# Kernel tuning notes

Hardware: AMD Instinct MI355X
Metric: run time of the kernel (lower is better)

The kernel has to match this reference:

```python
"""Hybrid decoder layer: parallel head groups (RG-LRU | Mamba-2 SSD) + PEER channel mixer.

Input  x: (BATCH, SEQ, D_MODEL) float32.
Output  : (BATCH, SEQ, D_MODEL) = final RMSNorm of the residual stream after DEPTH layers.
Each layer:
  h = RMSNorm(x); p = h @ W_in (one combined projection, columns partitioned among head groups)
  group A (RG-LRU, 16 heads): conv4 -> block-diagonal gates -> linear recurrence (lax.scan) * gelu(gate)
  group B (Mamba-2 SSD, 16 heads, 2 B/C groups): conv4 on x/B/C -> silu -> chunked SSD scan + D skip
                            -> RMSNorm(y * silu(z))
  x = x + concat(A, B) @ W_out
  x = x + PEER(RMSNorm(x))   (8 retrieval heads, product keys, 128^2 single-neuron experts)
"""
import math
import jax, jax.numpy as jnp
from jax import lax
import numpy as np

D_MODEL = 2048
BATCH = 8
SEQ = 2048
DEPTH = 1

D_MIX = D_MODEL
CONV_WIDTH = 4
LRU_WIDTH = D_MIX // 2
LRU_HEADS = 16
LRU_HEAD_DIM = LRU_WIDTH // LRU_HEADS
LRU_C = 8.0
SSD_WIDTH = D_MIX - LRU_WIDTH
SSD_HEAD_DIM = 64
SSD_HEADS = SSD_WIDTH // SSD_HEAD_DIM
SSD_GROUPS = 2
SSD_STATE = 128
SSD_CHUNK = 128
SSD_CONV_DIM = SSD_WIDTH + 2 * SSD_GROUPS * SSD_STATE
IN_SPLITS = (LRU_WIDTH, LRU_WIDTH, SSD_WIDTH, SSD_CONV_DIM, SSD_HEADS)
IN_PROJ_DIM = sum(IN_SPLITS)
PEER_HEADS = 8
PEER_N_KEYS = 128
PEER_N_EXPERTS = PEER_N_KEYS * PEER_N_KEYS
PEER_QUERY_DIM = 256
PEER_HALF = PEER_QUERY_DIM // 2
PEER_TOPK = 16
PEER_TOKEN_BLOCK = 128
EPS = 1e-6


def rmsnorm(x, w):
    xf = x.astype(jnp.float32)
    y = xf * lax.rsqrt(jnp.mean(xf * xf, axis=-1, keepdims=True) + EPS)
    return (y * w.astype(jnp.float32)).astype(x.dtype)


def causal_depthwise_conv(x, w, b):
    c = x.shape[-1]
    y = lax.conv_general_dilated(
        x, w[:, None, :].astype(x.dtype), window_strides=(1,),
        padding=[(CONV_WIDTH - 1, 0)], dimension_numbers=('NWC', 'WIO', 'NWC'),
        feature_group_count=c)
    return y + b.astype(x.dtype)


def rglru(xb, wa, ba, wx, bx, lam):
    bsz, s, w = xb.shape
    xh = xb.reshape(bsz, s, LRU_HEADS, LRU_HEAD_DIM)
    r = jax.nn.sigmoid((jnp.einsum('bshi,hij->bshj', xh, wa).reshape(bsz, s, w) + ba).astype(jnp.float32))
    i = jax.nn.sigmoid((jnp.einsum('bshi,hij->bshj', xh, wx).reshape(bsz, s, w) + bx).astype(jnp.float32))
    log_a = -LRU_C * r * jax.nn.softplus(-lam.astype(jnp.float32))
    a = jnp.exp(log_a)
    b = jnp.sqrt(-jnp.expm1(2.0 * log_a)) * (i * xb.astype(jnp.float32))

    def step(h, ab):
        a_t, b_t = ab
        h = a_t * h + b_t
        return h, h

    _, hs = lax.scan(step, jnp.zeros((bsz, w), jnp.float32),
                     (a.transpose(1, 0, 2), b.transpose(1, 0, 2)))
    return hs.transpose(1, 0, 2).astype(xb.dtype)


def segsum(x):
    t = x.shape[-1]
    xx = jnp.broadcast_to(x[..., None], x.shape + (t,))
    xx = jnp.where(jnp.tril(jnp.ones((t, t), bool), -1), xx, 0.0)
    ss = jnp.cumsum(xx, axis=-2)
    return jnp.where(jnp.tril(jnp.ones((t, t), bool), 0), ss, -jnp.inf)


def ssd_chunked(x, dt, a, bm, cm):
    bsz, s, h, p = x.shape
    nc = s // SSD_CHUNK
    rep = h // SSD_GROUPS
    bh = jnp.repeat(bm, rep, axis=2).reshape(bsz, nc, SSD_CHUNK, h, SSD_STATE)
    ch = jnp.repeat(cm, rep, axis=2).reshape(bsz, nc, SSD_CHUNK, h, SSD_STATE)
    xc = (x * dt[..., None]).reshape(bsz, nc, SSD_CHUNK, h, p)
    adt = (a * dt).reshape(bsz, nc, SSD_CHUNK, h).transpose(0, 3, 1, 2)
    a_cs = jnp.cumsum(adt, axis=-1)
    lmat = jnp.exp(segsum(adt))
    scores = jnp.einsum('bclhn,bcshn->bhcls', ch, bh) * lmat
    y_diag = jnp.einsum('bhcls,bcshp->bclhp', scores, xc)
    decay_states = jnp.exp(a_cs[..., -1:] - a_cs)
    states = jnp.einsum('bclhn,bhcl,bclhp->bchpn', bh, decay_states, xc)
    states = jnp.concatenate([jnp.zeros_like(states[:, :1]), states], axis=1)
    chunk_decay = jnp.exp(segsum(jnp.pad(a_cs[..., -1], ((0, 0), (0, 0), (1, 0)))))
    states = jnp.einsum('bhzc,bchpn->bzhpn', chunk_decay, states)[:, :-1]
    y_off = jnp.einsum('bclhn,bchpn,bhcl->bclhp', ch, states, jnp.exp(a_cs))
    return (y_diag + y_off).reshape(bsz, s, h, p)


def peer(h, wq, sub_keys, u, v):
    bsz, s, d = h.shape
    q = (h @ wq).astype(jnp.float32).reshape(bsz, s, PEER_HEADS, 2, PEER_HALF)
    sc = jnp.einsum('bshkd,hknd->bshkn', q, sub_keys.astype(jnp.float32))
    s1, i1 = lax.top_k(sc[..., 0, :], PEER_TOPK)
    s2, i2 = lax.top_k(sc[..., 1, :], PEER_TOPK)
    cand_s = (s1[..., :, None] + s2[..., None, :]).reshape(bsz, s, PEER_HEADS, PEER_TOPK * PEER_TOPK)
    cand_i = (i1[..., :, None] * PEER_N_KEYS + i2[..., None, :]).reshape(bsz, s, PEER_HEADS, PEER_TOPK * PEER_TOPK)
    top_s, top_pos = lax.top_k(cand_s, PEER_TOPK)
    idx = jnp.take_along_axis(cand_i, top_pos, axis=-1)
    g = jax.nn.softmax(top_s, axis=-1)
    n_blocks = (bsz * s) // PEER_TOKEN_BLOCK
    hb = h.reshape(n_blocks, PEER_TOKEN_BLOCK, d)
    ib = idx.reshape(n_blocks, PEER_TOKEN_BLOCK, PEER_HEADS * PEER_TOPK)
    gb = g.astype(h.dtype).reshape(n_blocks, PEER_TOKEN_BLOCK, PEER_HEADS * PEER_TOPK)

    def block(args):
        hx, ix, gx = args
        u_sel = jnp.take(u, ix, axis=0)
        act = jax.nn.gelu(jnp.einsum('tkd,td->tk', u_sel, hx))
        v_sel = jnp.take(v, ix, axis=0)
        return jnp.einsum('tk,tkd->td', gx * act, v_sel)

    out = lax.map(block, (hb, ib, gb))
    return out.reshape(bsz, s, d)


def setup_inputs(seed: int = 0) -> dict:
    key = jax.random.key(seed)
    ks = jax.random.split(key, 32)
    f32 = jnp.float32

    def nrm(k, shape, scale):
        return jax.random.normal(k, shape, f32) * scale

    def gain(k, shape):
        return 1.0 + 0.02 * jax.random.normal(k, shape, f32)

    a8 = jax.random.uniform(ks[10], (DEPTH, LRU_WIDTH), f32, 0.9, 0.999)
    sig = a8 ** (1.0 / LRU_C)
    lru_lambda = jnp.log(sig) - jnp.log1p(-sig)
    dt0 = jnp.exp(jax.random.uniform(ks[13], (DEPTH, SSD_HEADS), f32, math.log(1e-3), math.log(1e-1)))
    ssd_dt_bias = dt0 + jnp.log(-jnp.expm1(-dt0))
    ssd_a_log = jnp.log(jax.random.uniform(ks[14], (DEPTH, SSD_HEADS), f32, 1.0, 16.0))
    return {
        'x': nrm(ks[0], (BATCH, SEQ, D_MODEL), 1.0),
        'norm_mix_w': gain(ks[1], (DEPTH, D_MODEL)),
        'w_in': nrm(ks[2], (DEPTH, D_MODEL, IN_PROJ_DIM), D_MODEL ** -0.5),
        'lru_conv_w': nrm(ks[3], (DEPTH, CONV_WIDTH, LRU_WIDTH), CONV_WIDTH ** -0.5),
        'lru_conv_b': nrm(ks[4], (DEPTH, LRU_WIDTH), 0.02),
        'lru_wa': nrm(ks[5], (DEPTH, LRU_HEADS, LRU_HEAD_DIM, LRU_HEAD_DIM), LRU_HEAD_DIM ** -0.5),
        'lru_ba': nrm(ks[6], (DEPTH, LRU_WIDTH), 0.02),
        'lru_wx': nrm(ks[7], (DEPTH, LRU_HEADS, LRU_HEAD_DIM, LRU_HEAD_DIM), LRU_HEAD_DIM ** -0.5),
        'lru_bx': nrm(ks[8], (DEPTH, LRU_WIDTH), 0.02),
        'lru_lambda': lru_lambda,
        'ssd_conv_w': nrm(ks[11], (DEPTH, CONV_WIDTH, SSD_CONV_DIM), CONV_WIDTH ** -0.5),
        'ssd_conv_b': nrm(ks[12], (DEPTH, SSD_CONV_DIM), 0.02),
        'ssd_dt_bias': ssd_dt_bias,
        'ssd_a_log': ssd_a_log,
        'ssd_d': gain(ks[15], (DEPTH, SSD_HEADS)),
        'ssd_norm_w': gain(ks[16], (DEPTH, SSD_WIDTH)),
        'w_out': nrm(ks[17], (DEPTH, D_MIX, D_MODEL), D_MIX ** -0.5),
        'norm_ffn_w': gain(ks[18], (DEPTH, D_MODEL)),
        'peer_wq': nrm(ks[19], (DEPTH, D_MODEL, PEER_HEADS * PEER_QUERY_DIM), D_MODEL ** -0.5),
        'peer_sub_keys': nrm(ks[20], (DEPTH, PEER_HEADS, 2, PEER_N_KEYS, PEER_HALF), PEER_HALF ** -0.5),
        'peer_u': nrm(ks[21], (DEPTH, PEER_N_EXPERTS, D_MODEL), D_MODEL ** -0.5),
        'peer_v': nrm(ks[22], (DEPTH, PEER_N_EXPERTS, D_MODEL), 0.1),
        'norm_final_w': gain(ks[23], (D_MODEL,)),
    }


def reference(x, norm_mix_w, w_in, lru_conv_w, lru_conv_b, lru_wa, lru_ba, lru_wx, lru_bx,
              lru_lambda, ssd_conv_w, ssd_conv_b, ssd_dt_bias, ssd_a_log, ssd_d, ssd_norm_w,
              w_out, norm_ffn_w, peer_wq, peer_sub_keys, peer_u, peer_v, norm_final_w):
    bsz, s, _ = x.shape
    split_at = [int(v) for v in np.cumsum(IN_SPLITS)[:-1]]
    for l in range(DEPTH):
        h = rmsnorm(x, norm_mix_w[l])
        proj = h @ w_in[l]
        lru_x, lru_gate, ssd_z, ssd_xbc, ssd_dt = jnp.split(proj, split_at, axis=-1)
        xl = causal_depthwise_conv(lru_x, lru_conv_w[l], lru_conv_b[l])
        y_lru = rglru(xl, lru_wa[l], lru_ba[l], lru_wx[l], lru_bx[l], lru_lambda[l]) * jax.nn.gelu(lru_gate)
        xbc = jax.nn.silu(causal_depthwise_conv(ssd_xbc, ssd_conv_w[l], ssd_conv_b[l]))
        xs, bm, cm = jnp.split(xbc, [SSD_WIDTH, SSD_WIDTH + SSD_GROUPS * SSD_STATE], axis=-1)
        xs_h = xs.astype(jnp.float32).reshape(bsz, s, SSD_HEADS, SSD_HEAD_DIM)
        dt = jax.nn.softplus(ssd_dt.astype(jnp.float32) + ssd_dt_bias[l].astype(jnp.float32))
        a = -jnp.exp(ssd_a_log[l].astype(jnp.float32))
        y = ssd_chunked(xs_h, dt, a,
                        bm.astype(jnp.float32).reshape(bsz, s, SSD_GROUPS, SSD_STATE),
                        cm.astype(jnp.float32).reshape(bsz, s, SSD_GROUPS, SSD_STATE))
        y = y + ssd_d[l].astype(jnp.float32)[:, None] * xs_h
        y = y.reshape(bsz, s, SSD_WIDTH).astype(x.dtype)
        y_ssd = rmsnorm(y * jax.nn.silu(ssd_z), ssd_norm_w[l])
        x = x + jnp.concatenate([y_lru, y_ssd], axis=-1) @ w_out[l]
        h = rmsnorm(x, norm_ffn_w[l])
        x = x + peer(h, peer_wq[l], peer_sub_keys[l], peer_u[l], peer_v[l])
    return rmsnorm(x, norm_final_w)
```

## Files before the change

kernel.hip:

```cpp
#include <hip/hip_runtime.h>
#include <hip/hip_cooperative_groups.h>
#include <cstdio>
namespace cg = cooperative_groups;

#ifndef DBL_PHASE
#define DBL_PHASE -1
#endif
#ifndef SINGLE_LAUNCH
#define SINGLE_LAUNCH 1
#endif

typedef unsigned short bf16_t;
typedef short bf16x8 __attribute__((ext_vector_type(8)));
typedef float f32x4 __attribute__((ext_vector_type(4)));
typedef unsigned u32x4 __attribute__((ext_vector_type(4)));
typedef unsigned u32x2 __attribute__((ext_vector_type(2)));
typedef __bf16 bf2_t __attribute__((ext_vector_type(2)));

#define T_TOK 16384
#define DM 2048
#define LDP 4736
#define NPAD1 4864
#define NTHR 512
#define HTHR 256
// ... 61 lines not shown
}
__device__ __forceinline__ float softplus_(float x) { return fmaxf(x, 0.f) + log1pf(__expf(-fabsf(x))); }
__device__ __forceinline__ f32x4 mfma16(bf16x8 a, bf16x8 b, f32x4 c) {
  return __builtin_amdgcn_mfma_f32_16x16x32_bf16(a, b, c, 0, 0, 0);
}
__device__ __forceinline__ bf16x8 as_frag(u32x4 v) { return __builtin_bit_cast(bf16x8, v); }
__device__ __forceinline__ int sw256(int row, int chunk) { return row * 256 + ((chunk ^ (row & 15)) << 4); }
__device__ __forceinline__ int sw128(int row, int chunk) { return row * 128 + ((chunk ^ ((row >> 1) & 7)) << 4); }

__device__ __forceinline__ bf16_t* sinb_ptr(unsigned char* ws, int b, int c, int hh) {
  return (bf16_t*)(ws + (b < 4 ? OFF_SINB_LO : OFF_SINB_HI)) + (size_t)(((b & 3) * 16 + c) * 16 + hh) * 8192;
}
__device__ __forceinline__ float rs_from_ssq2(const float* ssq2, int row) {
  const f32x4* pp = (const f32x4*)(ssq2 + (size_t)row * 32);
  float s = 0.f;
#pragma unroll
  for (int i = 0; i < 8; ++i) { f32x4 v = pp[i]; s += v[0] + v[1] + v[2] + v[3]; }
  return rsqrtf(s * (1.f / 2048.f) + EPSV);
}
__device__ __forceinline__ float rs_from_ssq(const float* ssq, int row) {
  const f32x4* pp = (const f32x4*)(ssq + (size_t)row * 16);
  float s = 0.f;
#pragma unroll
  for (int i = 0; i < 4; ++i) { f32x4 v = pp[i]; s += v[0] + v[1] + v[2] + v[3]; }
  return rsqrtf(s * (1.f / 1024.f) + EPSV);
}

__device__ void transpose_tile(const float* __restrict__ src, int ld_src, int r0, int c0, int c_valid,
                               bf16_t* __restrict__ dst, int ld_dst, const float* __restrict__ scale, int scale_from,
                               float* tile, bool valid) {
  const int tid = threadIdx.x & 255;
  {
    const int j = tid & 63, i0 = tid >> 6;
#pragma unroll 4
    for (int ii = 0; ii < 16; ++ii) {
      const int i = i0 + 4 * ii;
      float v = 0.f;
      if (valid && c0 + j < c_valid) {
        v = src[(size_t)(r0 + i) * ld_src + c0 + j];
        if (scale != nullptr && (r0 + i) >= scale_from) v *= scale[r0 + i - scale_from];
      }
      tile[i * 65 + j] = v;
    }
  }
  __syncthreads();
  {
    const int i = tid & 63, j0 = tid >> 6;
#pragma unroll 4
    for (int jj = 0; jj < 16; ++jj) {
      const int j = j0 + 4 * jj;
      if (valid) dst[(size_t)(c0 + j) * ld_dst + r0 + i] = (bf16_t)(pk2(tile[i * 65 + j], 0.f) & 0xffffu);
    }
  }
  __syncthreads();
}

__device__ void phase_prep(const Params& p, unsigned char* smem) {
  const int tid = threadIdx.x, lane = tid & 63, wid = tid >> 6, hb = tid >> 8;
  unsigned char* ws = p.ws;
  bf16_t* xb = (bf16_t*)(ws + OFF_XB);
  float* rs1 = (float*)(ws + OFF_RS1);
  for (int t = blockIdx.x * 8 + wid; t < T_TOK; t += gridDim.x * 8) {
    const float* xr = p.x + (size_t)t * DM;
    bf16_t* xo = xb + (size_t)t * DM;
    float ss = 0.f;
#pragma unroll
    for (int c = 0; c < 8; ++c) {
      f32x4 v = *(const f32x4*)(xr + c * 256 + lane * 4);
      ss += v[0] * v[0] + v[1] * v[1] + v[2] * v[2] + v[3] * v[3];
      u32x2 o = {pk2(v[0], v[1]), pk2(v[2], v[3])};
      *(u32x2*)(xo + c * 256 + lane * 4) = o;
    }
    ss = wave_sum(ss);
    if (lane == 0) rs1[t] = rsqrtf(ss * (1.f / 2048.f) + EPSV);
  }
  float* tile = (float*)(smem + hb * SMEM_HALF);
  const int NT_WIN = 32 * 76, NT_SQ = 32 * 32;
  const int total = NT_WIN + 2 * NT_SQ + 32;
  for (int u0 = blockIdx.x * 2; u0 < total; u0 += gridDim.x * 2) {
    const bool valid = (u0 + hb) < total;
    const int u = valid ? (u0 + hb) : u0;
    if (u < NT_WIN) {
      const int ri = u & 31, cj = u >> 5;
      transpose_tile(p.w_in, 4624, ri * 64, cj * 64, 4624, (bf16_t*)(ws + OFF_WINT), 2048, p.norm_mix_w, 0, tile, valid);
// ... 243 lines not shown
  o[0] = b0[0]; o[1] = b0[1]; o[2] = b0[2]; o[3] = b0[3];
  o[4] = b1[0]; o[5] = b1[1]; o[6] = b1[2]; o[7] = b1[3];
#pragma unroll
  for (int k = 0; k < 4; ++k) {
    if (tt_in_seq - 3 + k >= 0) {
      u32x4 v = *(const u32x4*)(proj + (size_t)(t - 3 + k) * LDP + col);
      f32x4 w0 = *(const f32x4*)(cw + k * ld_w + ch), w1 = *(const f32x4*)(cw + k * ld_w + ch + 4);
      o[0] += w0[0] * bflo(v[0]); o[1] += w0[1] * bfhi(v[0]);
      o[2] += w0[2] * bflo(v[1]); o[3] += w0[3] * bfhi(v[1]);
      o[4] += w1[0] * bflo(v[2]); o[5] += w1[1] * bfhi(v[2]);
      o[6] += w1[2] * bflo(v[3]); o[7] += w1[3] * bfhi(v[3]);
    }
  }
}
__device__ __forceinline__ void conv4(const bf16_t* __restrict__ proj, int t, int tt_in_seq, int col,
                                      const float* __restrict__ cw, int ld_w, const float* __restrict__ cb, int ch,
                                      float* o) {
  f32x4 b0 = *(const f32x4*)(cb + ch);
  o[0] = b0[0]; o[1] = b0[1]; o[2] = b0[2]; o[3] = b0[3];
#pragma unroll
  for (int k = 0; k < 4; ++k) {
    if (tt_in_seq - 3 + k >= 0) {
      u32x2 v = *(const u32x2*)(proj + (size_t)(t - 3 + k) * LDP + col);
      f32x4 w0 = *(const f32x4*)(cw + k * ld_w + ch);
      o[0] += w0[0] * bflo(v[0]); o[1] += w0[1] * bfhi(v[0]);
      o[2] += w0[2] * bflo(v[1]); o[3] += w0[3] * bfhi(v[1]);
    }
  }
}
__device__ __forceinline__ bf16x8 cfrag(const Params& p, const bf16_t* proj, int t, int tseq, int g, int n8) {
  const bf16_t* cact = (const bf16_t*)(p.ws + OFF_CACT);
  return as_frag(*(const u32x4*)(cact + (size_t)t * 256 + g * 128 + n8));
}
__device__ void conv_prepass(const Params& p) {
  unsigned char* ws = p.ws;
  const bf16_t* proj = (const bf16_t*)(ws + OFF_PROJ);
  bf16_t* xact = (bf16_t*)(ws + OFF_XACT);
  bf16_t* bact = (bf16_t*)(ws + OFF_BACT);
  bf16_t* cact = (bf16_t*)(ws + OFF_CACT);
  for (int i = blockIdx.x * NTHR + threadIdx.x; i < T_TOK * 192; i += gridDim.x * NTHR) {
    const int t = i / 192, ch = (i - t * 192) * 8;
    float o[8];
    conv8(proj, t, t & 2047, 3072 + ch, p.ssd_conv_w, 1536, p.ssd_conv_b, ch, o);
#pragma unroll
    for (int e = 0; e < 8; ++e) o[e] = silu_(o[e]);
    u32x4 r = {pk2(o[0], o[1]), pk2(o[2], o[3]), pk2(o[4], o[5]), pk2(o[6], o[7])};
    bf16_t* dst = ch < 1024 ? xact + (size_t)t * 1024 + ch : (ch < 1280 ? bact + (size_t)t * 256 + (ch - 1024) : cact + (size_t)t * 256 + (ch - 1280));
    *(u32x4*)dst = r;
  }
}

__device__ void lru_local_unit(const Params& p, unsigned char* smem, int unit) {
  const int tid = threadIdx.x & 255, lane = tid & 63, wid = tid >> 6, l15 = lane & 15, q4 = lane >> 4;
  const int hh = unit & 15, c = (unit >> 4) & 15, b = unit >> 8;
  const int t0 = b * 2048 + c * 128, ch0 = hh * 64;
  unsigned char* ws = p.ws;
  const bf16_t* proj = (const bf16_t*)(ws + OFF_PROJ);
  float* R1 = (float*)smem;
  float* R2 = (float*)(smem + 33536);
  float* R3 = (float*)(smem + 33536 + 32768);
#pragma unroll 11
  for (int e = tid; e < 131 * 64; e += HTHR) {
    const int r = e >> 6, j = e & 63, tt = r - 3;
    float v = 0.f;
    if (c * 128 + tt >= 0) v = bf2f(proj[(size_t)(t0 + tt) * LDP + ch0 + j]);
    R1[e] = v;
  }
  __syncthreads();
  {
    const int j = tid & 63;
    const float cb = p.lru_conv_b[ch0 + j];
    const float w0 = p.lru_conv_w[0 * 1024 + ch0 + j], w1 = p.lru_conv_w[1 * 1024 + ch0 + j],
                w2 = p.lru_conv_w[2 * 1024 + ch0 + j], w3 = p.lru_conv_w[3 * 1024 + ch0 + j];
// ... 331 lines not shown
      for (int r = 0; r < 4; ++r) { y[r] = y[r] * silu_(z[r]); ss += y[r] * y[r]; }
      u32x2 o = {pk2(y[0], y[1]), pk2(y[2], y[3])};
      *(u32x2*)(A2 + t * DM + 1024 + ch) = o;
    }
    ss += __shfl_xor(ss, 16);
    ss += __shfl_xor(ss, 32);
    if (q4 == 0) ssq[t * 16 + hh] = ss;
  }
}

__device__ void phase_mix_final(const Params& p) {
  unsigned char* ws = p.ws;
  const bf16_t* proj = (const bf16_t*)(ws + OFF_PROJ);
  const f32x4* hloc = (const f32x4*)(ws + OFF_HLOC);
  const f32x4* cumA = (const f32x4*)(ws + OFF_CUMA);
  const float* lcarry = (const float*)(ws + OFF_LCARRY);
  bf16_t* A2 = (bf16_t*)(ws + OFF_XB);
  for (int u = blockIdx.x * 2 + (threadIdx.x >> 8); u < 2048; u += gridDim.x * 2) ssd_final_unit(p, u);
#pragma unroll 4
  for (int i = blockIdx.x * NTHR + threadIdx.x; i < T_TOK * 256; i += gridDim.x * NTHR) {
    const int t = i >> 8, ch = (i & 255) * 4;
    f32x4 h = hloc[i], ca = cumA[i];
    f32x4 cr = *(const f32x4*)(lcarry + (size_t)(t >> 7) * 1024 + ch);
    u32x2 gg = *(const u32x2*)(proj + (size_t)t * LDP + 1024 + ch);
    float y0 = (h[0] + ca[0] * cr[0]) * gelu_(bflo(gg[0]));
    float y1 = (h[1] + ca[1] * cr[1]) * gelu_(bfhi(gg[0]));
    float y2 = (h[2] + ca[2] * cr[2]) * gelu_(bflo(gg[1]));
    float y3 = (h[3] + ca[3] * cr[3]) * gelu_(bfhi(gg[1]));
    u32x2 o = {pk2(y0, y1), pk2(y2, y3)};
    *(u32x2*)(A2 + (size_t)t * DM + ch) = o;
  }
}

__device__ void convert_uv(const Params& p) {
  unsigned char* ws = p.ws;
  const int lane = threadIdx.x & 63, wid = threadIdx.x >> 6;
  unsigned char* tb = ws + OFF_XB;
  float* scales = (float*)(ws + OFF_SCALES);
  for (int row = blockIdx.x * 8 + wid; row < 32768; row += gridDim.x * 8) {
    const bool isv = row >= 16384;
    const int e = row & 16383;
    const float* src = (isv ? p.peer_v : p.peer_u) + (size_t)e * DM + lane * 32;
    float vals[32];
    float ss = 0.f;
#pragma unroll
    for (int q = 0; q < 8; ++q) {
      f32x4 t = *(const f32x4*)(src + q * 4);
      if (!isv) t *= *(const f32x4*)(p.norm_ffn_w + lane * 32 + q * 4);
#pragma unroll
      for (int k = 0; k < 4; ++k) {
        vals[q * 4 + k] = t[k];
        ss += t[k] * t[k];
      }
    }
    ss = wave_sum(ss);
    const float rms = sqrtf(ss * (1.f / 2048.f));
    const float sc = rms * (2.6f / 7.f);
    const float inv = sc > 0.f ? 1.f / sc : 0.f;
    u32x4 o;
#pragma unroll
    for (int m = 0; m < 4; ++m) {
      unsigned w = 0;
#pragma unroll
      for (int j = 0; j < 4; ++j) {
        const float lo = fminf(fmaxf(rintf(vals[m * 8 + j] * inv), -7.f), 7.f);
        const float hi = fminf(fmaxf(rintf(vals[m * 8 + 4 + j] * inv), -7.f), 7.f);
        const unsigned bl = (unsigned)((int)lo + 8), bh = (unsigned)((int)hi + 8);
        w |= (bl | (bh << 4)) << (8 * j);
      }
      o[m] = w;
    }
    *(u32x4*)(tb + (size_t)row * 1024 + lane * 16) = o;
    if (lane == 0) scales[row] = sc;
  }
}

__device__ const unsigned char cand_tab[64] = {
    0x00, 0x01, 0x02, 0x03, 0x04, 0x05, 0x06, 0x07, 0x08, 0x09, 0x0a, 0x0b, 0x0c, 0x0d, 0x0e, 0x0f,
    0x10, 0x11, 0x12, 0x13, 0x14, 0x15, 0x16, 0x17,
    0x20, 0x21, 0x22, 0x23, 0x24,
    0x30, 0x31, 0x32, 0x33,
    0x40, 0x41, 0x42,
    0x50, 0x51, 0x60, 0x61, 0x70, 0x71,
    0x80, 0x90, 0xa0, 0xb0, 0xc0, 0xd0, 0xe0, 0xf0,
    0xff, 0xff, 0xff, 0xff, 0xff, 0xff, 0xff, 0xff, 0xff, 0xff, 0xff, 0xff, 0xff, 0xff};

__device__ __forceinline__ unsigned ord_key(float f) {
  unsigned u = __float_as_uint(f);
  return u ^ ((u >> 31) ? 0xffffffffu : 0x80000000u);
}
__device__ __forceinline__ float ord_dec(unsigned k) {
  unsigned u = (k >> 31) ? (k ^ 0x80000000u) : ~k;
  return __uint_as_float(u);
}

__device__ void topk_unit(const Params& p, unsigned char* smem, int unit) {
  const int tid = threadIdx.x & 255, lane = tid & 63, wid = tid >> 6, l15 = lane & 15, q4 = lane >> 4;
  const int h = unit & 7, tile = unit >> 3;
  const int tok0 = tile * 64 + wid * 16;
  unsigned char* ws = p.ws;
// ... 102 lines not shown
      }
    }
    float cs = 0.f;
    unsigned ck = 0u;
    if (lane < 50) {
      cs = tops[ca] + tops[16 + cbb];
      ck = (ord_key(cs) & ~255u) | (unsigned)(255 - (ca * 16 + cbb));
    }
    int rkA = 0, rkB = 0;
#pragma unroll
    for (int j = 0; j < 50; j += 2) {
      const unsigned oj = (unsigned)__builtin_amdgcn_readlane((int)ck, j);
      const unsigned oj2 = (unsigned)__builtin_amdgcn_readlane((int)ck, j + 1);
      rkA += (oj > ck) ? 1 : 0;
      rkB += (oj2 > ck) ? 1 : 0;
    }
    const int rk = rkA + rkB;
    const float mx = tops[0] + tops[16];
    const bool sel = (lane < 50) && (rk < 16);
    const float ev = sel ? __expf(cs - mx) : 0.f;
    const float sum = wave_sum(ev);
    if (sel) {
      const size_t o = (size_t)(tok0 + tk) * 128 + h * 16 + rk;
      idxo[o] = topi[ca] * 128 + topi[16 + cbb];
      go[o] = ev * __builtin_amdgcn_rcpf(sum);
    }
  }
}

__device__ __forceinline__ float ub0(unsigned w) { return (float)(w & 0xffu); }
__device__ __forceinline__ float ub1(unsigned w) { return (float)((w >> 8) & 0xffu); }
__device__ __forceinline__ float ub2(unsigned w) { return (float)((w >> 16) & 0xffu); }
__device__ __forceinline__ float ub3(unsigned w) { return (float)(w >> 24); }

#define GROWS 8
#ifndef USE_SDOT4
#define USE_SDOT4 1
#endif
typedef float f32x2 __attribute__((ext_vector_type(2)));
__device__ void phase_gather(const Params& p) {
  const int tid = threadIdx.x, lane = tid & 63, wid = tid >> 6;
  unsigned char* ws = p.ws;
  const unsigned char* ub = ws + OFF_XB;
  const unsigned char* vb = ws + OFF_XB + 16 * MIB;
  const float* scales = (const float*)(ws + OFF_SCALES);
  const int* idxg = (const int*)(ws + OFF_IDX);
  const float* gg = (const float*)(ws + OFF_G);
  const float* ssq2 = (const float*)(ws + OFF_SSQ2);
  const bool b5 = (lane & 32) != 0, b4 = (lane & 16) != 0, b3 = (lane & 8) != 0;
  const int srcl = ((lane & 1) << 3) | (((lane >> 1) & 1) << 4) | (((lane >> 2) & 1) << 5);
  for (int t = blockIdx.x * 8 + wid; t < T_TOK; t += gridDim.x * 8) {
    const int id0 = idxg[(size_t)t * 128 + lane], id1 = idxg[(size_t)t * 128 + 64 + lane];
    const float g0 = gg[(size_t)t * 128 + lane], g1 = gg[(size_t)t * 128 + 64 + lane];
    const float su0 = scales[id0], su1 = scales[id1], sv0 = scales[16384 + id0], sv1 = scales[16384 + id1];
    float* orow = p.out + (size_t)t * DM + lane * 32;
    int xlo[4], xhi[4];
    float sx;
    int sumq;
    {
      float xr[32];
      float amax = 0.f;
#pragma unroll
      for (int q = 0; q < 8; ++q) {
        f32x4 v = *(const f32x4*)(orow + q * 4);
#pragma unroll
        for (int k = 0; k < 4; ++k) { xr[q * 4 + k] = v[k]; amax = fmaxf(amax, fabsf(v[k])); }
      }
#pragma unroll
      for (int o = 32; o > 0; o >>= 1) amax = fmaxf(amax, __shfl_xor(amax, o));
      sx = amax * (1.f / 127.f);
      const float inv = amax > 0.f ? 127.f / amax : 0.f;
      int sq_ = 0;
#pragma unroll
      for (int m = 0; m < 4; ++m) {
        unsigned wl = 0, wh = 0;
#pragma unroll
        for (int j = 0; j < 4; ++j) {
          const int a_ = __float2int_rn(xr[m * 8 + j] * inv), b_ = __float2int_rn(xr[m * 8 + 4 + j] * inv);
          sq_ += a_ + b_;
          wl |= ((unsigned)a_ & 0xffu) << (8 * j);
          wh |= ((unsigned)b_ & 0xffu) << (8 * j);
        }
        xlo[m] = (int)wl;
        xhi[m] = (int)wh;
      }
#pragma unroll
      for (int o = 32; o > 0; o >>= 1) sq_ += __shfl_xor(sq_, o);
      sumq = sq_;
    }
    float sq = (lane < 32) ? ssq2[(size_t)t * 32 + lane] : 0.f;
    sq = wave_sum(sq);
    const float rs2 = rsqrtf(sq * (1.f / 2048.f) + EPSV);
    float w0 = 0.f, w1 = 0.f;
#pragma unroll 1
    for (int half = 0; half < 2; ++half) {
      const int idv = half ? id1 : id0;
      int wv = 0;
      u32x4 rr[3][GROWS];
#pragma unroll
      for (int k = 0; k < GROWS; ++k) {
        const int e = __builtin_amdgcn_readlane(idv, k);
        rr[0][k] = *(const u32x4*)(ub + (size_t)e * 1024 + lane * 16);
        const int e2 = __builtin_amdgcn_readlane(idv, GROWS + k);
        rr[1][k] = *(const u32x4*)(ub + (size_t)e2 * 1024 + lane * 16);
      }
#pragma unroll
      for (int gi = 0; gi < 64 / GROWS; ++gi) {
        const int j0 = gi * GROWS;
        if (gi + 2 < 64 / GROWS) {
#pragma unroll
          for (int k = 0; k < GROWS; ++k) {
            const int e = __builtin_amdgcn_readlane(idv, j0 + 2 * GROWS + k);
            rr[(gi + 2) % 3][k] = *(const u32x4*)(ub + (size_t)e * 1024 + lane * 16);
          }
        }
        int dv[GROWS];
#pragma unroll
        for (int k = 0; k < GROWS; ++k) {
          int d = 0;
#pragma unroll
          for (int m = 0; m < 4; ++m) {
            const unsigned w = rr[gi % 3][k][m];
            const int lo = (int)(w & 0x0f0f0f0fu), hi = (int)((w >> 4) & 0x0f0f0f0fu);
            d = __builtin_amdgcn_sdot4(lo, xlo[m], d, false);
            d = __builtin_amdgcn_sdot4(hi, xhi[m], d, false);
          }
          dv[k] = d;
        }
        int a4[4], a2[2];
#pragma unroll
        for (int k = 0; k < 4; ++k) {
          const int mine = b5 ? dv[k + 4] : dv[k], oth = b5 ? dv[k] : dv[k + 4];
          a4[k] = mine + __shfl_xor(oth, 32);
        }
#pragma unroll
        for (int k = 0; k < 2; ++k) {
          const int mine = b4 ? a4[k + 2] : a4[k], oth = b4 ? a4[k] : a4[k + 2];
          a2[k] = mine + __shfl_xor(oth, 16);
        }
        int c1;
        {
          const int mine = b3 ? a2[1] : a2[0], oth = b3 ? a2[0] : a2[1];
          c1 = mine + __shfl_xor(oth, 8);
        }
        c1 += __shfl_xor(c1, 4);
        c1 += __shfl_xor(c1, 2);
        c1 += __shfl_xor(c1, 1);
        const int val = __shfl(c1, srcl);
        if ((lane & ~7) == j0) wv = val;
      }
      const float su = half ? su1 : su0;
      const float a = gelu_((float)(wv - 8 * sumq) * (su * sx * rs2));
      if (half) w1 = a * g1 * sv1; else w0 = a * g0 * sv0;
    }
    float wmax = fmaxf(fabsf(w0), fabsf(w1));
#pragma unroll
    for (int o = 32; o > 0; o >>= 1) wmax = fmaxf(wmax, __shfl_xor(wmax, o));
    const float sw = wmax * (1.f / 127.f);
    const float winv = wmax > 0.f ? 127.f / wmax : 0.f;
    const int q0 = __float2int_rn(w0 * winv), q1 = __float2int_rn(w1 * winv);
    int wsumq = q0 + q1;
#pragma unroll
    for (int o = 32; o > 0; o >>= 1) wsumq += __shfl_xor(wsumq, o);
    int pk0 = (int)(((unsigned)q0 & 0xffu) << (8 * (lane & 3))), pk1 = (int)(((unsigned)q1 & 0xffu) << (8 * (lane & 3)));
    pk0 |= __shfl_xor(pk0, 1); pk0 |= __shfl_xor(pk0, 2);
    pk1 |= __shfl_xor(pk1, 1); pk1 |= __shfl_xor(pk1, 2);
    int acc[32];
#pragma unroll
    for (int i = 0; i < 32; ++i) acc[i] = 0;
#pragma unroll 1
    for (int half = 0; half < 2; ++half) {
      const int idv = half ? id1 : id0;
      const int pkv = half ? pk1 : pk0;
      u32x4 rr[3][GROWS];
#pragma unroll
      for (int k = 0; k < GROWS; ++k) {
        const int e = __builtin_amdgcn_readlane(idv, k);
        rr[0][k] = *(const u32x4*)(vb + (size_t)e * 1024 + lane * 16);
        const int e2 = __builtin_amdgcn_readlane(idv, GROWS + k);
        rr[1][k] = *(const u32x4*)(vb + (size_t)e2 * 1024 + lane * 16);
      }
#pragma unroll
      for (int gi = 0; gi < 64 / GROWS; ++gi) {
        const int j0 = gi * GROWS;
        if (gi + 2 < 64 / GROWS) {
#pragma unroll
          for (int k = 0; k < GROWS; ++k) {
// ... 111 lines not shown
      xb_add(&bar[XB_XGEN(b.x)], 1u);
      asm volatile("s_waitcnt vmcnt(0)" ::: "memory");
    } else {
      XB_SPIN(xb_ld(&bar[XB_XGEN(b.x)]) == gen, bar);
      __builtin_amdgcn_fence(__ATOMIC_ACQUIRE, "agent");
      asm volatile("s_waitcnt vmcnt(0)" ::: "memory");
    }
  }
  __syncthreads();
}

__global__ void __launch_bounds__(NTHR, 2) fwd_kernel(Params p) {
  __shared__ __attribute__((aligned(16))) unsigned char smem[SMEM_BYTES];
  __shared__ uint4 xb_words;
  cg::grid_group grid = cg::this_grid();
  unsigned char* ws = p.ws;
  if (threadIdx.x == 0) xb_words = make_uint4(0u, 0u, 0u, 0u);
  __syncthreads();
  XcdBarrier xb = xcd_barrier_post((unsigned*)(ws + OFF_BAR), (volatile XLAS unsigned*)&xb_words);
  const int hb = threadIdx.x >> 8;
  unsigned char* hsm = smem + hb * SMEM_HALF;
#define PHASE_ON(n) (p.phase_lo <= (n) && (n) <= p.phase_hi)
#define PHASE_SYNC(n) if (p.coop && PHASE_ON(n) && (n) < p.phase_hi) { if (p.coop == 2) grid.sync(); else xcd_barrier(xb); }
  if (PHASE_ON(0)) phase_prep(p, smem);
  PHASE_SYNC(0)
  if (PHASE_ON(1)) {
    pg8::Gemm g{(const bf16_t*)(ws + OFF_XB), (const bf16_t*)(ws + OFF_WINT), T_TOK, NPAD1, 2048};
    pg8::SimpleOrder S; S.init(T_TOK, NPAD1, gridDim.x, blockIdx.x);
    pg8::Epi1 E{(const float*)(ws + OFF_RS1), (bf16_t*)(ws + OFF_PROJ)};
    pg8::gemm_phase<pg8::Epi1, pg8::SimpleOrder, 0>((PG8_LAS unsigned char*)smem, g, S, E);
  }
  PHASE_SYNC(1)
  if (PHASE_ON(2)) {
    conv_prepass(p);
    if (p.coop) xcd_barrier(xb);
    for (int u0 = blockIdx.x * 2; u0 < 2048; u0 += gridDim.x * 2) ssd_local_unit(p, hsm, u0 + hb);
    for (int u0 = blockIdx.x * 2; u0 < 2048; u0 += gridDim.x * 2) lru_local_unit(p, hsm, u0 + hb);
  }
  PHASE_SYNC(2)
  if (PHASE_ON(3)) phase_carry(p);
  PHASE_SYNC(3)
  if (PHASE_ON(4)) phase_mix_final(p);
  PHASE_SYNC(4)
  if (PHASE_ON(5)) {
    pg8::Gemm g{(const bf16_t*)(ws + OFF_XB), (const bf16_t*)(ws + OFF_WOUTT), T_TOK, 2048, 2048};
    pg8::SimpleOrder S; S.init(T_TOK, 2048, gridDim.x, blockIdx.x);
    pg8::Epi2 E{p.x, p.out, (bf16_t*)(ws + OFF_X1B), (float*)(ws + OFF_SSQ2), (const float*)(ws + OFF_SSQ)};
    pg8::gemm_phase<pg8::Epi2, pg8::SimpleOrder, 16>((PG8_LAS unsigned char*)smem, g, S, E);
  }
  PHASE_SYNC(5)
  if (PHASE_ON(6)) {
    pg8::Gemm g{(const bf16_t*)(ws + OFF_X1B), (const bf16_t*)(ws + OFF_WQT), T_TOK, 2048, 2048};
    pg8::SimpleOrder S; S.init(T_TOK, 2048, gridDim.x, blockIdx.x);
    pg8::Epi3 E{(const float*)(ws + OFF_SSQ2), (bf16_t*)(ws + OFF_Q)};
    pg8::gemm_phase<pg8::Epi3, pg8::SimpleOrder, 0>((PG8_LAS unsigned char*)smem, g, S, E);
    convert_uv(p);
  }
  PHASE_SYNC(6)
  if (PHASE_ON(7)) {
    for (int u = blockIdx.x * 2 + hb; u < 2048; u += gridDim.x * 2) topk_unit(p, hsm, u);
  }
  PHASE_SYNC(7)
  if (PHASE_ON(8)) phase_gather(p);
}

extern "C" void kernel_launch(void* const* d_in, const int* in_sizes, int n_in, void* d_out, int out_size,
                              void* d_ws, size_t ws_size, hipStream_t stream) {
  Params p{};
  const float** fp = (const float**)&p;
  for (int i = 0; i < 23; ++i) fp[i] = (const float*)d_in[i];
  p.out = (float*)d_out;
  p.ws = (unsigned char*)d_ws;
  static int grid_blocks = 0;
  if (!grid_blocks) {
    int dev = 0, cus = 0, per_cu = 0;
    hipGetDevice(&dev);
    hipDeviceGetAttribute(&cus, hipDeviceAttributeMultiprocessorCount, dev);
    hipOccupancyMaxActiveBlocksPerMultiprocessor(&per_cu, fwd_kernel, NTHR, 0);
    if (per_cu < 1) per_cu = 1;
    if (per_cu > 1) per_cu = 1;
    grid_blocks = cus * per_cu;
  }
#if SINGLE_LAUNCH
  p.phase_lo = 0; p.phase_hi = 8; p.coop = 1;
  hipMemsetAsync((unsigned char*)d_ws + OFF_BAR, 0, XCD_BAR_WORDS * sizeof(unsigned), stream);
  void* args[] = {&p};
  hipError_t e = hipLaunchCooperativeKernel((void*)fwd_kernel, dim3(grid_blocks), dim3(NTHR), args, 0, stream);
  if (e != hipSuccess) fprintf(stderr, "cooperative launch failed: %s (grid %d)\n", hipGetErrorString(e), grid_blocks);
#else
  for (int ph = 0; ph <= 8; ++ph) {
    p.phase_lo = ph; p.phase_hi = ph; p.coop = 0;
    hipLaunchKernelGGL(fwd_kernel, dim3(grid_blocks), dim3(NTHR), 0, stream, p);
  }
#endif
}
```

Baseline: 2.179 ms.

## Restructure PEER gather scoring by expert region, overlap prepasses with unit loops

Expert-activation dot products move into a new pre-gather pass. That pass quantizes each token row once into signed 4-bit high and low nibbles. It then visits experts in four index regions so the U rows it gathers stay cache-resident, scores them with sdot8, and stores the results in a buffer the main gather reads. The U weights become signed 4-bit to match. The SSD conv prepass is interleaved with the LRU local units, and U/V conversion is interleaved with the top-k units, to hide their latency. The transpose tile now writes packed 4-element bf16 stores. Risks include a different quantization precision, extra workspace traffic, and reliance on every block getting the same partition count.

```diff
diff --git a/kernel.hip b/kernel.hip
--- a/kernel.hip
+++ b/kernel.hip
@@ -117,7 +117,7 @@
   const int tid = threadIdx.x & 255;
   {
     const int j = tid & 63, i0 = tid >> 6;
-#pragma unroll 4
+#pragma unroll
     for (int ii = 0; ii < 16; ++ii) {
       const int i = i0 + 4 * ii;
       float v = 0.f;
@@ -130,11 +130,13 @@
   }
   __syncthreads();
   {
-    const int i = tid & 63, j0 = tid >> 6;
-#pragma unroll 4
-    for (int jj = 0; jj < 16; ++jj) {
-      const int j = j0 + 4 * jj;
-      if (valid) dst[(size_t)(c0 + j) * ld_dst + r0 + i] = (bf16_t)(pk2(tile[i * 65 + j], 0.f) & 0xffffu);
+    const int i4 = tid & 15, j0 = tid >> 4;
+#pragma unroll
+    for (int jj = 0; jj < 4; ++jj) {
+      const int j = j0 + 16 * jj;
+      const float* tp = tile + (4 * i4) * 65 + j;
+      u32x2 o = {pk2(tp[0], tp[65]), pk2(tp[130], tp[195])};
+      if (valid) *(u32x2*)(dst + (size_t)(c0 + j) * ld_dst + r0 + 4 * i4) = o;
     }
   }
   __syncthreads();
@@ -444,13 +446,13 @@
   const bf16_t* cact = (const bf16_t*)(p.ws + OFF_CACT);
   return as_frag(*(const u32x4*)(cact + (size_t)t * 256 + g * 128 + n8));
 }
-__device__ void conv_prepass(const Params& p) {
+__device__ void conv_prepass(const Params& p, int part, int nparts) {
   unsigned char* ws = p.ws;
   const bf16_t* proj = (const bf16_t*)(ws + OFF_PROJ);
   bf16_t* xact = (bf16_t*)(ws + OFF_XACT);
   bf16_t* bact = (bf16_t*)(ws + OFF_BACT);
   bf16_t* cact = (bf16_t*)(ws + OFF_CACT);
-  for (int i = blockIdx.x * NTHR + threadIdx.x; i < T_TOK * 192; i += gridDim.x * NTHR) {
+  for (int i = blockIdx.x * NTHR + threadIdx.x + part * (int)gridDim.x * NTHR; i < T_TOK * 192; i += nparts * (int)gridDim.x * NTHR) {
     const int t = i / 192, ch = (i - t * 192) * 8;
     float o[8];
     conv8(proj, t, t & 2047, 3072 + ch, p.ssd_conv_w, 1536, p.ssd_conv_b, ch, o);
@@ -848,12 +850,12 @@
   }
 }
 
-__device__ void convert_uv(const Params& p) {
+__device__ void convert_uv(const Params& p, int part, int nparts) {
   unsigned char* ws = p.ws;
   const int lane = threadIdx.x & 63, wid = threadIdx.x >> 6;
   unsigned char* tb = ws + OFF_XB;
   float* scales = (float*)(ws + OFF_SCALES);
-  for (int row = blockIdx.x * 8 + wid; row < 32768; row += gridDim.x * 8) {
+  for (int row = blockIdx.x * 8 + wid + part * (int)gridDim.x * 8; row < 32768; row += nparts * (int)gridDim.x * 8) {
     const bool isv = row >= 16384;
     const int e = row & 16383;
     const float* src = (isv ? p.peer_v : p.peer_u) + (size_t)e * DM + lane * 32;
@@ -881,7 +883,8 @@
       for (int j = 0; j < 4; ++j) {
         const float lo = fminf(fmaxf(rintf(vals[m * 8 + j] * inv), -7.f), 7.f);
         const float hi = fminf(fmaxf(rintf(vals[m * 8 + 4 + j] * inv), -7.f), 7.f);
-        const unsigned bl = (unsigned)((int)lo + 8), bh = (unsigned)((int)hi + 8);
+        const unsigned bl = isv ? (unsigned)((int)lo + 8) : ((unsigned)(int)lo & 0xfu);
+        const unsigned bh = isv ? (unsigned)((int)hi + 8) : ((unsigned)(int)hi & 0xfu);
         w |= (bl | (bh << 4)) << (8 * j);
       }
       o[m] = w;
@@ -1050,6 +1053,118 @@
 __device__ __forceinline__ float ub1(unsigned w) { return (float)((w >> 8) & 0xffu); }
 __device__ __forceinline__ float ub2(unsigned w) { return (float)((w >> 16) & 0xffu); }
 __device__ __forceinline__ float ub3(unsigned w) { return (float)(w >> 24); }
+
+#define OFF_XQ OFF_YPART
+#define OFF_WBUF OFF_ST
+__device__ void phase_gather_u(const Params& p) {
+  const int tid = threadIdx.x, lane = tid & 63, wid = tid >> 6;
+  unsigned char* ws = p.ws;
+  const unsigned char* ub = ws + OFF_XB;
+  const int* idxg = (const int*)(ws + OFF_IDX);
+  u32x4* xq = (u32x4*)(ws + OFF_XQ);
+  int* wbuf = (int*)(ws + OFF_WBUF);
+  float* sxa = (float*)(ws + OFF_WBUF + 8 * MIB);
+  const bool b5 = (lane & 32) != 0, b4 = (lane & 16) != 0, b3 = (lane & 8) != 0;
+  const int srcl = ((lane & 1) << 3) | (((lane >> 1) & 1) << 4) | (((lane >> 2) & 1) << 5);
+  const int tbase = blockIdx.x * 8 + wid, tstride = gridDim.x * 8;
+  for (int t = tbase; t < T_TOK; t += tstride) {
+    const float* orow = p.out + (size_t)t * DM + lane * 32;
+    float xr[32];
+    float amax = 0.f;
+#pragma unroll
+    for (int q = 0; q < 8; ++q) {
+      f32x4 v = *(const f32x4*)(orow + q * 4);
+#pragma unroll
+      for (int k = 0; k < 4; ++k) { xr[q * 4 + k] = v[k]; amax = fmaxf(amax, fabsf(v[k])); }
+    }
+#pragma unroll
+    for (int o = 32; o > 0; o >>= 1) amax = fmaxf(amax, __shfl_xor(amax, o));
+    const float inv = amax > 0.f ? 119.f / amax : 0.f;
+    u32x4 ph, pl;
+#pragma unroll
+    for (int m = 0; m < 4; ++m) {
+      unsigned wh = 0, wl = 0;
+#pragma unroll
+      for (int j = 0; j < 4; ++j) {
+        const int a_ = __float2int_rn(xr[m * 8 + j] * inv), b_ = __float2int_rn(xr[m * 8 + 4 + j] * inv);
+        const int ah = (a_ + 8) >> 4, bh = (b_ + 8) >> 4;
+        const int al = a_ - 16 * ah, bl = b_ - 16 * bh;
+        wh |= (((unsigned)ah & 0xfu) | (((unsigned)bh & 0xfu) << 4)) << (8 * j);
+        wl |= (((unsigned)al & 0xfu) | (((unsigned)bl & 0xfu) << 4)) << (8 * j);
+      }
+      ph[m] = wh;
+      pl[m] = wl;
+    }
+    xq[((size_t)t * 64 + lane) * 2] = ph;
+    xq[((size_t)t * 64 + lane) * 2 + 1] = pl;
+    if (lane == 0) sxa[t] = amax * (1.f / 119.f);
+  }
+  asm volatile("s_waitcnt vmcnt(0)" ::: "memory");
+#pragma unroll 1
+  for (int r = 0; r < 4; ++r) {
+#pragma unroll 1
+    for (int t = tbase; t < T_TOK; t += tstride) {
+      const u32x4 ph = xq[((size_t)t * 64 + lane) * 2], pl = xq[((size_t)t * 64 + lane) * 2 + 1];
+      const int idA = idxg[(size_t)t * 128 + lane], idB = idxg[(size_t)t * 128 + 64 + lane];
+      unsigned long long m0 = __ballot((idA >> 12) == r), m1 = __ballot((idB >> 12) == r);
+      while (m0 | m1) {
+        int jk[16];
+        u32x4 rw[16];
+        const int nvalid = min((int)(__popcll(m0) + __popcll(m1)), 16);
+        int jfirst, efirst;
+        if (m0) { jfirst = __builtin_amdgcn_readfirstlane(__ffsll((long long)m0) - 1); efirst = __builtin_amdgcn_readlane(idA, jfirst); }
+        else { const int j1 = __builtin_amdgcn_readfirstlane(__ffsll((long long)m1) - 1); efirst = __builtin_amdgcn_readlane(idB, j1); jfirst = 64 + j1; }
+#pragma unroll
+        for (int k = 0; k < 16; ++k) {
+          int j = jfirst, e = efirst;
+          if (m0) { const int jj = __builtin_amdgcn_readfirstlane(__ffsll((long long)m0) - 1); m0 &= m0 - 1ull; j = jj; e = __builtin_amdgcn_readlane(idA, jj); }
+          else if (m1) { const int jj = __builtin_amdgcn_readfirstlane(__ffsll((long long)m1) - 1); m1 &= m1 - 1ull; j = 64 + jj; e = __builtin_amdgcn_readlane(idB, jj); }
+          jk[k] = j;
+          rw[k] = *(const u32x4*)(ub + (size_t)e * 1024 + lane * 16);
+        }
+#pragma unroll
+        for (int bt = 0; bt < 2; ++bt) {
+          int dv[8];
+#pragma unroll
+          for (int k = 0; k < 8; ++k) {
+            int dh = 0, dl = 0;
+#pragma unroll
+            for (int q = 0; q < 4; ++q) {
+              dh = __builtin_amdgcn_sdot8((int)rw[bt * 8 + k][q], (int)ph[q], dh, false);
+              dl = __builtin_amdgcn_sdot8((int)rw[bt * 8 + k][q], (int)pl[q], dl, false);
+            }
+            dv[k] = 16 * dh + dl;
+          }
+          int a4[4], a2[2];
+#pragma unroll
+          for (int k = 0; k < 4; ++k) {
+            const int mine = b5 ? dv[k + 4] : dv[k], oth = b5 ? dv[k] : dv[k + 4];
+            a4[k] = mine + __shfl_xor(oth, 32);
+          }
+#pragma unroll
+          for (int k = 0; k < 2; ++k) {
+            const int mine = b4 ? a4[k + 2] : a4[k], oth = b4 ? a4[k] : a4[k + 2];
+            a2[k] = mine + __shfl_xor(oth, 16);
+          }
+          int c1;
+          {
+            const int mine = b3 ? a2[1] : a2[0], oth = b3 ? a2[0] : a2[1];
+            c1 = mine + __shfl_xor(oth, 8);
+          }
+          c1 += __shfl_xor(c1, 4);
+          c1 += __shfl_xor(c1, 2);
+          c1 += __shfl_xor(c1, 1);
+          const int val = __shfl(c1, srcl);
+          int jsel = jk[bt * 8];
+#pragma unroll
+          for (int k = 1; k < 8; ++k) jsel = (lane == k) ? jk[bt * 8 + k] : jsel;
+          if (lane < 8 && lane < nvalid - bt * 8) wbuf[(size_t)t * 128 + jsel] = val;
+        }
+      }
+    }
+  }
+  asm volatile("s_waitcnt vmcnt(0)" ::: "memory");
+}
 
 #define GROWS 8
 #ifndef USE_SDOT4
@@ -1072,105 +1187,14 @@
     const float g0 = gg[(size_t)t * 128 + lane], g1 = gg[(size_t)t * 128 + 64 + lane];
     const float su0 = scales[id0], su1 = scales[id1], sv0 = scales[16384 + id0], sv1 = scales[16384 + id1];
     float* orow = p.out + (size_t)t * DM + lane * 32;
-    int xlo[4], xhi[4];
-    float sx;
-    int sumq;
-    {
-      float xr[32];
-      float amax = 0.f;
-#pragma unroll
-      for (int q = 0; q < 8; ++q) {
-        f32x4 v = *(const f32x4*)(orow + q * 4);
-#pragma unroll
-        for (int k = 0; k < 4; ++k) { xr[q * 4 + k] = v[k]; amax = fmaxf(amax, fabsf(v[k])); }
-      }
-#pragma unroll
-      for (int o = 32; o > 0; o >>= 1) amax = fmaxf(amax, __shfl_xor(amax, o));
-      sx = amax * (1.f / 127.f);
-      const float inv = amax > 0.f ? 127.f / amax : 0.f;
-      int sq_ = 0;
-#pragma unroll
-      for (int m = 0; m < 4; ++m) {
-        unsigned wl = 0, wh = 0;
-#pragma unroll
-        for (int j = 0; j < 4; ++j) {
-          const int a_ = __float2int_rn(xr[m * 8 + j] * inv), b_ = __float2int_rn(xr[m * 8 + 4 + j] * inv);
-          sq_ += a_ + b_;
-          wl |= ((unsigned)a_ & 0xffu) << (8 * j);
-          wh |= ((unsigned)b_ & 0xffu) << (8 * j);
-        }
-        xlo[m] = (int)wl;
-        xhi[m] = (int)wh;
-      }
-#pragma unroll
-      for (int o = 32; o > 0; o >>= 1) sq_ += __shfl_xor(sq_, o);
-      sumq = sq_;
-    }
+    const float sx = ((const float*)(ws + OFF_WBUF + 8 * MIB))[t];
     float sq = (lane < 32) ? ssq2[(size_t)t * 32 + lane] : 0.f;
     sq = wave_sum(sq);
     const float rs2 = rsqrtf(sq * (1.f / 2048.f) + EPSV);
-    float w0 = 0.f, w1 = 0.f;
-#pragma unroll 1
-    for (int half = 0; half < 2; ++half) {
-      const int idv = half ? id1 : id0;
-      int wv = 0;
-      u32x4 rr[3][GROWS];
-#pragma unroll
-      for (int k = 0; k < GROWS; ++k) {
-        const int e = __builtin_amdgcn_readlane(idv, k);
-        rr[0][k] = *(const u32x4*)(ub + (size_t)e * 1024 + lane * 16);
-        const int e2 = __builtin_amdgcn_readlane(idv, GROWS + k);
-        rr[1][k] = *(const u32x4*)(ub + (size_t)e2 * 1024 + lane * 16);
-      }
-#pragma unroll
-      for (int gi = 0; gi < 64 / GROWS; ++gi) {
-        const int j0 = gi * GROWS;
-        if (gi + 2 < 64 / GROWS) {
-#pragma unroll
-          for (int k = 0; k < GROWS; ++k) {
-            const int e = __builtin_amdgcn_readlane(idv, j0 + 2 * GROWS + k);
-            rr[(gi + 2) % 3][k] = *(const u32x4*)(ub + (size_t)e * 1024 + lane * 16);
-          }
-        }
-        int dv[GROWS];
-#pragma unroll
-        for (int k = 0; k < GROWS; ++k) {
-          int d = 0;
-#pragma unroll
-          for (int m = 0; m < 4; ++m) {
-            const unsigned w = rr[gi % 3][k][m];
-            const int lo = (int)(w & 0x0f0f0f0fu), hi = (int)((w >> 4) & 0x0f0f0f0fu);
-            d = __builtin_amdgcn_sdot4(lo, xlo[m], d, false);
-            d = __builtin_amdgcn_sdot4(hi, xhi[m], d, false);
-          }
-          dv[k] = d;
-        }
-        int a4[4], a2[2];
-#pragma unroll
-        for (int k = 0; k < 4; ++k) {
-          const int mine = b5 ? dv[k + 4] : dv[k], oth = b5 ? dv[k] : dv[k + 4];
-          a4[k] = mine + __shfl_xor(oth, 32);
-        }
-#pragma unroll
-        for (int k = 0; k < 2; ++k) {
-          const int mine = b4 ? a4[k + 2] : a4[k], oth = b4 ? a4[k] : a4[k + 2];
-          a2[k] = mine + __shfl_xor(oth, 16);
-        }
-        int c1;
-        {
-          const int mine = b3 ? a2[1] : a2[0], oth = b3 ? a2[0] : a2[1];
-          c1 = mine + __shfl_xor(oth, 8);
-        }
-        c1 += __shfl_xor(c1, 4);
-        c1 += __shfl_xor(c1, 2);
-        c1 += __shfl_xor(c1, 1);
-        const int val = __shfl(c1, srcl);
-        if ((lane & ~7) == j0) wv = val;
-      }
-      const float su = half ? su1 : su0;
-      const float a = gelu_((float)(wv - 8 * sumq) * (su * sx * rs2));
-      if (half) w1 = a * g1 * sv1; else w0 = a * g0 * sv0;
-    }
+    const int* wbuf = (const int*)(ws + OFF_WBUF);
+    const int d0 = wbuf[(size_t)t * 128 + lane], d1 = wbuf[(size_t)t * 128 + 64 + lane];
+    const float w0 = gelu_((float)d0 * (su0 * sx * rs2)) * g0 * sv0;
+    const float w1 = gelu_((float)d1 * (su1 * sx * rs2)) * g1 * sv1;
     float wmax = fmaxf(fabsf(w0), fabsf(w1));
 #pragma unroll
     for (int o = 32; o > 0; o >>= 1) wmax = fmaxf(wmax, __shfl_xor(wmax, o));
@@ -1348,10 +1372,18 @@
   }
   PHASE_SYNC(1)
   if (PHASE_ON(2)) {
-    conv_prepass(p);
+    {
+      const int u_step = gridDim.x * 2;
+      const int nk = (int)blockIdx.x * 2 < 2048 ? (2048 - (int)blockIdx.x * 2 + u_step - 1) / u_step : 0;
+      if (nk == 0) conv_prepass(p, 0, 1);
+      int kk = 0;
+      for (int u0 = blockIdx.x * 2; u0 < 2048; u0 += u_step, ++kk) {
+        lru_local_unit(p, hsm, u0 + hb);
+        conv_prepass(p, kk, nk);
+      }
+    }
     if (p.coop) xcd_barrier(xb);
     for (int u0 = blockIdx.x * 2; u0 < 2048; u0 += gridDim.x * 2) ssd_local_unit(p, hsm, u0 + hb);
-    for (int u0 = blockIdx.x * 2; u0 < 2048; u0 += gridDim.x * 2) lru_local_unit(p, hsm, u0 + hb);
   }
   PHASE_SYNC(2)
   if (PHASE_ON(3)) phase_carry(p);
@@ -1370,14 +1402,20 @@
     pg8::SimpleOrder S; S.init(T_TOK, 2048, gridDim.x, blockIdx.x);
     pg8::Epi3 E{(const float*)(ws + OFF_SSQ2), (bf16_t*)(ws + OFF_Q)};
     pg8::gemm_phase<pg8::Epi3, pg8::SimpleOrder, 0>((PG8_LAS unsigned char*)smem, g, S, E);
-    convert_uv(p);
   }
   PHASE_SYNC(6)
   if (PHASE_ON(7)) {
-    for (int u = blockIdx.x * 2 + hb; u < 2048; u += gridDim.x * 2) topk_unit(p, hsm, u);
+    const int u_first = blockIdx.x * 2 + hb, u_step = gridDim.x * 2;
+    const int nk = u_first < 2048 ? (2048 - u_first + u_step - 1) / u_step : 0;
+    if (nk == 0) convert_uv(p, 0, 1);
+    int kk = 0;
+    for (int u = u_first; u < 2048; u += u_step, ++kk) {
+      topk_unit(p, hsm, u);
+      convert_uv(p, kk, nk);
+    }
   }
   PHASE_SYNC(7)
-  if (PHASE_ON(8)) phase_gather(p);
+  if (PHASE_ON(8)) { phase_gather_u(p); phase_gather(p); }
 }
 
 extern "C" void kernel_launch(void* const* d_in, const int* in_sizes, int n_in, void* d_out, int out_size,
```

After: 2.095 ms. 3.9% less time.
